# Performance work log

Hardware: AMD Instinct MI355X
Metric: run time of the kernel (lower is better)

Reference implementation:

```python
"""Hybrid bidirectional encoder trunk (DEPTH layers) applied to two request batches with shared weights.

Inputs:
  x_prompt (BATCH, SEQ, D_MODEL), x_sample (DEC_BATCH, DEC_SEQ, D_MODEL)
  per-layer stacked weights (leading axis DEPTH).
Outputs:
  (y_prompt (BATCH, SEQ, D_MODEL), y_sample (DEC_BATCH, DEC_SEQ, D_MODEL)).

Each layer (sandwich RMSNorm around each sub-layer):
  h = RMSNorm(x); z = h @ W_in  (one combined projection partitioned into
      attention q/k/v for 3 dilation head groups, short-conv B/C/h, and two gate logits)
  branch A: bidirectional dilated sliding-window attention (LongNet mixture of
      dilations (128,1),(512,4),(2048,16)), rotary on q/k, keys gathered by stride,
      group outputs combined per head slot weighted by softmax denominators, -> W_a
  branch B: y = W_c( B * conv3_centred( C * h_c ) )
  merge: sigmoid(g_a) * A + sigmoid(g_c) * B, then W_o; x += RMSNorm(.)
  channel mixer: x += RMSNorm( W_down relu(W_up RMSNorm(x))^2 )
"""
import jax, jax.numpy as jnp
from jax import lax
import numpy as np

D_MODEL = 1024
BATCH = 8
SEQ = 4096
DEPTH = 2
DEC_BATCH = 4
DEC_SEQ = 4096

HEAD_DIM = 64
HEADS_PER_GROUP = 4
WINDOWS = (128, 512, 2048)
DILATIONS = (1, 4, 16)
N_GROUPS = 3
RADII = tuple(w // (2 * r) for w, r in zip(WINDOWS, DILATIONS))
ATTN_QKV_WIDTH = N_GROUPS * HEADS_PER_GROUP * HEAD_DIM
ATTN_OUT_WIDTH = HEADS_PER_GROUP * HEAD_DIM
CONV_WIDTH = D_MODEL
CONV_KERNEL = 3
D_FF = 4 * D_MODEL
ROPE_THETA = 10000.0
NORM_EPS = 1e-6
NEG_INF = -1e30
SPLIT_SIZES = (ATTN_QKV_WIDTH, ATTN_QKV_WIDTH, ATTN_QKV_WIDTH,
               CONV_WIDTH, CONV_WIDTH, CONV_WIDTH, D_MODEL, D_MODEL)
IN_WIDTH = sum(SPLIT_SIZES)


def rms_norm(x, g):
    xf = x.astype(jnp.float32)
    y = xf * lax.rsqrt(jnp.mean(xf * xf, axis=-1, keepdims=True) + NORM_EPS)
    return (y * g.astype(jnp.float32)).astype(x.dtype)


def rope_tables(seq):
    inv = ROPE_THETA ** (-jnp.arange(0, HEAD_DIM, 2, dtype=jnp.float32) / HEAD_DIM)
    ang = jnp.arange(seq, dtype=jnp.float32)[:, None] * inv[None, :]
    ang = jnp.concatenate([ang, ang], axis=-1)
    return jnp.cos(ang), jnp.sin(ang)


def apply_rope(t, cos, sin):
    tf = t.astype(jnp.float32)
    half = HEAD_DIM // 2
    rot = jnp.concatenate([-tf[..., half:], tf[..., :half]], axis=-1)
    c = cos[None, :, None, None, :]
    s = sin[None, :, None, None, :]
    return (tf * c + rot * s).astype(t.dtype)


def dilated_window_attention(q, k, v, dilation, radius):
    """Each query i attends to keys i + dilation * j, |j| <= radius (bidirectional).
    q, k, v: [B, S, H, D]. Returns out [B, S, H, D] (float32) and lse [B, S, H].
    Positions are split into residue classes mod dilation (strided gather), then a
    banded block window of half-width `radius` is applied inside each class."""
    b, s, h, d = q.shape
    L = s // dilation
    blk = radius
    nblk = -(-L // blk)
    lp = nblk * blk

    def to_classes(t):
        return t.reshape(b, L, dilation, h, d)

    qc = jnp.pad(to_classes(q), ((0, 0), (0, lp - L), (0, 0), (0, 0), (0, 0)))
    kv_pad = ((0, 0), (blk, lp - L + blk), (0, 0), (0, 0), (0, 0))
    kc = jnp.pad(to_classes(k), kv_pad)
    vc = jnp.pad(to_classes(v), kv_pad)
    qb = qc.reshape(b, nblk, blk, dilation, h, d)
    kb = kc.reshape(b, nblk + 2, blk, dilation, h, d)
    vb = vc.reshape(b, nblk + 2, blk, dilation, h, d)
    kw = jnp.concatenate([kb[:, :-2], kb[:, 1:-1], kb[:, 2:]], axis=2)
    vw = jnp.concatenate([vb[:, :-2], vb[:, 1:-1], vb[:, 2:]], axis=2)

    scores = jnp.einsum('bnqrhd,bnkrhd->bnrhqk', qb, kw,
                        preferred_element_type=jnp.float32) * (d ** -0.5)
    q_pos = jnp.arange(nblk)[:, None] * blk + jnp.arange(blk)[None, :]
    k_pos = jnp.arange(nblk)[:, None] * blk - blk + jnp.arange(3 * blk)[None, :]
    kp = k_pos[:, None, :]
    valid = (jnp.abs(q_pos[:, :, None] - kp) <= radius) & (kp >= 0) & (kp < L)
    scores = jnp.where(valid[None, :, None, None], scores, NEG_INF)
    m = jnp.max(scores, axis=-1, keepdims=True)
    p = jnp.exp(scores - m)
    l = jnp.sum(p, axis=-1, keepdims=True)
    o = jnp.einsum('bnrhqk,bnkrhd->bnrhqd', p, vw.astype(jnp.float32)) / l
    lse = (m + jnp.log(l))[..., 0]
    o = jnp.transpose(o, (0, 1, 4, 2, 3, 5)).reshape(b, lp, dilation, h, d)[:, :L]
    lse = jnp.transpose(lse, (0, 1, 4, 2, 3)).reshape(b, lp, dilation, h)[:, :L]
    return o.reshape(b, s, h, d), lse.reshape(b, s, h)


def encoder_layer(x, g_mix_pre, g_mix_post, g_mlp_pre, g_mlp_post, w_in, w_attn_out,
                  conv_w, w_conv_out, w_out, w_up, w_down, cos, sin):
    b, s, _ = x.shape
    hn = rms_norm(x, g_mix_pre)
    z = hn @ w_in
    q, k, v, conv_b, conv_c, conv_h, gate_a, gate_c = jnp.split(
        z, np.cumsum(SPLIT_SIZES)[:-1].tolist(), axis=-1)

    grp = (b, s, N_GROUPS, HEADS_PER_GROUP, HEAD_DIM)
    q = apply_rope(q.reshape(grp), cos, sin)
    k = apply_rope(k.reshape(grp), cos, sin)
    v = v.reshape(grp)
    outs, lses = [], []
    for g in range(N_GROUPS):
        o_g, lse_g = dilated_window_attention(q[:, :, g], k[:, :, g], v[:, :, g],
                                              DILATIONS[g], RADII[g])
        outs.append(o_g)
        lses.append(lse_g)
    wts = jax.nn.softmax(jnp.stack(lses, axis=0), axis=0)
    attn = jnp.sum(wts[..., None] * jnp.stack(outs, axis=0), axis=0)
    y_a = attn.astype(x.dtype).reshape(b, s, ATTN_OUT_WIDTH) @ w_attn_out

    u = conv_c * conv_h
    up = jnp.pad(u, ((0, 0), (1, 1), (0, 0)))
    conv = up[:, :-2] * conv_w[0] + up[:, 1:-1] * conv_w[1] + up[:, 2:] * conv_w[2]
    y_c = (conv_b * conv) @ w_conv_out

    mixed = (jax.nn.sigmoid(gate_a) * y_a + jax.nn.sigmoid(gate_c) * y_c) @ w_out
    x = x + rms_norm(mixed, g_mix_post)

    hm = rms_norm(x, g_mlp_pre)
    f = jnp.square(jax.nn.relu(hm @ w_up)) @ w_down
    return x + rms_norm(f, g_mlp_post)


def run_trunk(x, g_mix_pre, g_mix_post, g_mlp_pre, g_mlp_post, w_in, w_attn_out,
              conv_w, w_conv_out, w_out, w_up, w_down):
    cos, sin = rope_tables(x.shape[1])
    for i in range(DEPTH):
        x = encoder_layer(x, g_mix_pre[i], g_mix_post[i], g_mlp_pre[i], g_mlp_post[i],
                          w_in[i], w_attn_out[i], conv_w[i], w_conv_out[i], w_out[i],
                          w_up[i], w_down[i], cos, sin)
    return x


def setup_inputs(seed: int = 0) -> dict:
    key = jax.random.key(seed)
    ks = jax.random.split(key, 16)
    f32 = jnp.float32

    def nrm(k, shape, scale):
        return jax.random.normal(k, shape, f32) * scale

    def gain(k):
        return 1.0 + 0.02 * jax.random.normal(k, (DEPTH, D_MODEL), f32)

    return {
        "x_prompt": jax.random.normal(ks[0], (BATCH, SEQ, D_MODEL), f32),
        "x_sample": jax.random.normal(ks[1], (DEC_BATCH, DEC_SEQ, D_MODEL), f32),
        "g_mix_pre": gain(ks[2]),
        "g_mix_post": gain(ks[3]),
        "g_mlp_pre": gain(ks[4]),
        "g_mlp_post": gain(ks[5]),
        "w_in": nrm(ks[6], (DEPTH, D_MODEL, IN_WIDTH), D_MODEL ** -0.5),
        "w_attn_out": nrm(ks[7], (DEPTH, ATTN_OUT_WIDTH, D_MODEL), ATTN_OUT_WIDTH ** -0.5),
        "conv_w": nrm(ks[8], (DEPTH, CONV_KERNEL, CONV_WIDTH), CONV_KERNEL ** -0.5),
        "w_conv_out": nrm(ks[9], (DEPTH, CONV_WIDTH, D_MODEL), CONV_WIDTH ** -0.5),
        "w_out": nrm(ks[10], (DEPTH, D_MODEL, D_MODEL), D_MODEL ** -0.5),
        "w_up": nrm(ks[11], (DEPTH, D_MODEL, D_FF), D_MODEL ** -0.5),
        "w_down": nrm(ks[12], (DEPTH, D_FF, D_MODEL), D_FF ** -0.5),
    }


def reference(x_prompt, x_sample, g_mix_pre, g_mix_post, g_mlp_pre, g_mlp_post, w_in,
              w_attn_out, conv_w, w_conv_out, w_out, w_up, w_down):
    y_prompt = run_trunk(x_prompt, g_mix_pre, g_mix_post, g_mlp_pre, g_mlp_post, w_in,
                         w_attn_out, conv_w, w_conv_out, w_out, w_up, w_down)
    y_sample = run_trunk(x_sample, g_mix_pre, g_mix_post, g_mlp_pre, g_mlp_post, w_in,
                         w_attn_out, conv_w, w_conv_out, w_out, w_up, w_down)
    return (y_prompt, y_sample)
```

## Files before the change

### kernel.hip

```cpp
#include <hip/hip_runtime.h>
#include <hip/hip_cooperative_groups.h>
#include <cstdio>
#include <cstdint>
namespace cg = cooperative_groups;
namespace pg8 {
#define PG8_LAS __attribute__((address_space(3)))
typedef unsigned short bf16_t;
typedef short bf16x8 __attribute__((ext_vector_type(8)));
typedef float f32x4 __attribute__((ext_vector_type(4)));
typedef unsigned u32x4 __attribute__((ext_vector_type(4)));
constexpr int BM = 256, BK = 64, HALF = 128, HTB = HALF * BK * 2  , STAGE_BYTES = 8 * HTB, NXCD = 8, WGM = 8;

__host__ __device__ __forceinline__ int lds_byte(int r, int c) { const int st = (r >> 4) * 2 + (c >> 5), rr = r & 15, cc = c & 31, ob = rr * 64 + cc * 2; return st * 1024 + (ob ^ (((ob >> 9) & 1) << 5)); }
__host__ __device__ __forceinline__ void stage_rc(int b, int& R, int& C) { const int st = b / 1024, sb = b % 1024, swz = sb ^ (((sb >> 9) & 1) << 5); R = (st >> 1) * 16 + swz / 64; C = (st & 1) * 32 + (swz % 64) / 2; }
__host__ __device__ __forceinline__ int perm32(int rho) { const int n = rho >> 4, i = rho & 15; return 8 * (i >> 2) + 4 * n + (i & 3); }

struct Unit { int pm, pn; };
struct Gemm { const bf16_t* A; const bf16_t* Bt; int M, N, K; };

struct StaticOrder {
    int nM, nN, nwg, G, c;
    __host__ __device__ void init(int M, int N, int G_, int c_) { nM = M / BM; nN = N / BM; nwg = nM * nN; G = G_; c = c_; }
    __host__ __device__ bool next(int i, Unit& u) const {
        const long L = (long)i * G + c; if (L >= nwg) return false;
// ... 185 lines not shown
            if constexpr (SP2) {
            PG8_LDB(B0, 0, 0); PG8_LDB(B1, 0, 1); PG8_SCHED; PG8_LDA(At, 0, 0); PG8_STAGE(PG8_SA(1, 1), a1 + hstep, voffA);
            PG8_WAIT_V(8); PG8_WAIT_L(0); PG8_BAR; PG8_MMA(0, 0, At, B0); PG8_MMA(0, 1, At, B1); PG8_BAR; PG8_SCHED;
            PG8_LDA(At, 0, 1); PG8_STAGE(PG8_SB(0, 0), b2, voffB); PG8_STAGE(PG8_SB(0, 1), b2 + hstep, voffB); PG8_STAGE(PG8_SA(0, 0), a2, voffA);
            PG8_WAIT_V(8); PG8_WAIT_L(0); PG8_BAR; PG8_MMA(1, 0, At, B0); PG8_MMA(1, 1, At, B1); PG8_BAR; PG8_SCHED;
            PG8_LDB(B0, 1, 0); PG8_LDB(B1, 1, 1); PG8_SCHED; PG8_LDA(At, 1, 0); PG8_STAGE(PG8_SA(0, 1), a2 + hstep, voffA);
            PG8_WAIT_V(8); PG8_WAIT_L(0); PG8_BAR; PG8_MMA(0, 0, At, B0); PG8_MMA(0, 1, At, B1); PG8_BAR; PG8_SCHED;
            PG8_LDA(At, 1, 1); PG8_STAGE(PG8_SB(1, 0), b3, voffB); PG8_STAGE(PG8_SB(1, 1), b3 + hstep, voffB); PG8_STAGE(PG8_SA(1, 0), a3, voffA);
            PG8_WAIT_V(8); PG8_WAIT_L(0); PG8_BAR; PG8_MMA(1, 0, At, B0); PG8_MMA(1, 1, At, B1); PG8_BAR; PG8_SCHED;
            } else {
            PG8_LDB(B0, 0, 0); PG8_SCHED; PG8_LDA(At, 0, 0); PG8_STAGE(PG8_SA(1, 1), a1 + hstep, voffA);
            PG8_WAIT_L(8); PG8_BAR; PG8_WAIT_L(0); PG8_MMA(0, 0, At, B0); PG8_BAR; PG8_SCHED;
            PG8_LDB(B1, 0, 1); PG8_STAGE(PG8_SB(0, 0), b2, voffB);
            PG8_BAR; PG8_WAIT_L(0); PG8_MMA(0, 1, At, B1); PG8_BAR;
            PG8_LDA(At, 0, 1); PG8_STAGE(PG8_SA(0, 0), a2, voffA);
            PG8_BAR; PG8_WAIT_L(0); PG8_MMA(1, 0, At, B0); PG8_BAR; PG8_SCHED;
            PG8_STAGE(PG8_SB(0, 1), b2 + hstep, voffB);
            PG8_WAIT_V(6); PG8_BAR; PG8_MMA(1, 1, At, B1); PG8_BAR;
            PG8_LDB(B0, 1, 0); PG8_SCHED; PG8_LDA(At, 1, 0); PG8_STAGE(PG8_SA(0, 1), a2 + hstep, voffA);
            PG8_WAIT_L(8); PG8_BAR; PG8_WAIT_L(0); PG8_MMA(0, 0, At, B0); PG8_BAR; PG8_SCHED;
            PG8_LDB(B1, 1, 1); PG8_STAGE(PG8_SB(1, 0), b3, voffB);
            PG8_BAR; PG8_WAIT_L(0); PG8_MMA(0, 1, At, B1); PG8_BAR;
            PG8_LDA(At, 1, 1); PG8_STAGE(PG8_SA(1, 0), a3, voffA);
            PG8_BAR; PG8_WAIT_L(0); PG8_MMA(1, 0, At, B0); PG8_BAR; PG8_SCHED;
            PG8_STAGE(PG8_SB(1, 1), b3 + hstep, voffB);
            PG8_WAIT_V(6); PG8_BAR; PG8_MMA(1, 1, At, B1); PG8_BAR;
            }
        }
        if constexpr (ALIGN_EPI) { if (wr == 0) PG8_BAR; }
        if constexpr (!Epi::AFTER_DRAIN) { E(acc, cur, wr, wc, fr, fq); S.done(cur); }
        if (!has_next) break;
#pragma unroll
        for (int a = 0; a < 2; ++a)
#pragma unroll
            for (int b = 0; b < 2; ++b)
#pragma unroll
                for (int m = 0; m < 4; ++m)
#pragma unroll
                    for (int n = 0; n < 2; ++n) acc[a][b][m][n] = (f32x4){0.f, 0.f, 0.f, 0.f};
        cur = nxt; cA = nA; cB = nB; ++ui;
        if constexpr (ALIGN_EPI) { if (wr == 1) PG8_BAR; }
    }
    PG8_WAIT_V(0);
    if constexpr (!ALIGN_EPI) { if (wr == 0) PG8_BAR; }
    PG8_BAR;
    if constexpr (Epi::AFTER_DRAIN) { E.fused(acc, cur, wr, wc, fr, fq, lds, wid, lane); S.done(cur); }
#undef PG8_SA
#undef PG8_SB
#undef PG8_STAGE
#undef PG8_LDA
#undef PG8_LDB
#undef PG8_MMA
#undef PG8_WAIT_V
#undef PG8_WAIT_L
#undef PG8_BAR
#undef PG8_SCHED
}
}

#define LAS __attribute__((address_space(3)))
typedef unsigned short bf16;
typedef unsigned v4u __attribute__((ext_vector_type(4)));
typedef unsigned v2u __attribute__((ext_vector_type(2)));
typedef float f32x4 __attribute__((ext_vector_type(4)));
typedef float f32x16 __attribute__((ext_vector_type(16)));
typedef short bf16x8 __attribute__((ext_vector_type(8)));
typedef short s16x4 __attribute__((ext_vector_type(4)));

constexpr int D = 1024, SEQ = 4096, NBATCH = 12, M = NBATCH * SEQ, INW = 7424, FF = 4096, DEPTH = 2, NPROMPT_ROWS = 8 * SEQ;
constexpr int CB = 4, MC = CB * SEQ, NCHUNK = NBATCH / CB;
constexpr int NWAVES = 8;
constexpr int LDS_BYTES = 147456;
constexpr float NORM_EPS = 1e-6f;
constexpr int ZQ = 0, ZK = 768, ZV = 1536, ZCB = 2304, ZCC = 3328, ZCH = 4352, ZGA = 5376, ZGC = 6400;

constexpr size_t WS_ROPE = 0;
constexpr size_t WS_RS = WS_ROPE + (size_t)SEQ * 32 * 8;
constexpr size_t WS_PART = WS_RS + (size_t)M * 4;
constexpr size_t WS_LSE = WS_PART + (size_t)MC * 16 * 4;
constexpr size_t WS_W = WS_LSE + (size_t)3 * MC * 4 * 4;
constexpr size_t LW_IN = 0, LW_A = LW_IN + (size_t)INW * D * 2, LW_C = LW_A + (size_t)D * 256 * 2, LW_O = LW_C + (size_t)D * D * 2,
                 LW_UP = LW_O + (size_t)D * D * 2, LW_DN = LW_UP + (size_t)FF * D * 2, LW_SIZE = LW_DN + (size_t)D * FF * 2;
constexpr size_t WS_XB = WS_W + DEPTH * LW_SIZE;
constexpr size_t WS_Z = WS_XB + (size_t)M * D * 2;
constexpr size_t WS_OG = WS_Z + (size_t)MC * INW * 2;
constexpr size_t WS_ATT = WS_OG + (size_t)3 * MC * 256 * 2;
constexpr size_t WS_RA = WS_ATT + (size_t)MC * 256 * 2;
constexpr size_t WS_RB = WS_RA + (size_t)MC * D * 2;
constexpr size_t WS_BAR = WS_RB + (size_t)MC * D * 2;
constexpr size_t WS_END = WS_BAR + 16384;
static_assert((size_t)MC * FF * 2 <= (size_t)MC * INW * 2, "H overlays Z");

__device__ __forceinline__ unsigned cvtpk(float lo, float hi) { unsigned r; asm volatile("v_cvt_pk_bf16_f32 %0, %1, %2" : "=v"(r) : "v"(lo), "v"(hi)); return r; }
__device__ __forceinline__ float blo(unsigned w) { return __uint_as_float(w << 16); }
__device__ __forceinline__ float bhi(unsigned w) { return __uint_as_float(w & 0xffff0000u); }
__device__ __forceinline__ float wave_sum(float v) {
#pragma unroll
    for (int o = 1; o < 64; o <<= 1) v += __shfl_xor(v, o);
    return v;
}
#define LDS_WAIT() asm volatile("s_waitcnt lgkmcnt(0)" ::: "memory")

struct Args { const float* in[13]; float* out; unsigned char* ws; };

__device__ __forceinline__ void p0_item(const float* W, int K, int N, bf16* WT, const float* gk, bool permqk, LAS float* scr, int item, int lane) {
    const int nblk = N / 32, kb = item / nblk, nb = item % nblk, k0 = 64 * kb, n0 = 32 * nb;
#pragma unroll 8
    for (int i = 0; i < 32; ++i) { const int kk = 2 * i + (lane >> 5); float w = W[(size_t)(k0 + kk) * N + n0 + (lane & 31)]; if (gk) w *= gk[k0 + kk]; scr[kk * 33 + (lane & 31)] = w; }
    LDS_WAIT(); asm volatile("" ::: "memory");
    const int c = lane & 7;
#pragma unroll
    for (int j = 0; j < 4; ++j) { const int n = (lane >> 3) + 8 * j; const LAS float* s = scr + (8 * c) * 33 + n;
        int nd = n0 + n;
        if (permqk && nd < 1536) { const int d = nd & 63; nd = (nd & ~63) + 8 * ((d & 31) >> 2) + 4 * (d >> 5) + (d & 3); }
        v4u o; o.x = cvtpk(s[0 * 33], s[1 * 33]); o.y = cvtpk(s[2 * 33], s[3 * 33]); o.z = cvtpk(s[4 * 33], s[5 * 33]); o.w = cvtpk(s[6 * 33], s[7 * 33]);
        *(v4u*)(WT + (size_t)nd * K + k0 + 8 * c) = o; }
    LDS_WAIT(); asm volatile("" ::: "memory");
}
__device__ __forceinline__ void sincos_d(double r, float& c, float& s) {
    const double r2 = r * r;
    double sp = 1.0 / 51090942171709440000.0;
    sp = sp * r2 - 1.0 / 121645100408832000.0; sp = sp * r2 + 1.0 / 355687428096000.0; sp = sp * r2 - 1.0 / 1307674368000.0; sp = sp * r2 + 1.0 / 6227020800.0;
    sp = sp * r2 - 1.0 / 39916800.0; sp = sp * r2 + 1.0 / 362880.0; sp = sp * r2 - 1.0 / 5040.0; sp = sp * r2 + 1.0 / 120.0; sp = sp * r2 - 1.0 / 6.0; sp = sp * r2 + 1.0;
    double cp = 1.0 / 1124000727777607680000.0;
    cp = cp * r2 - 1.0 / 2432902008176640000.0; cp = cp * r2 + 1.0 / 6402373705728000.0; cp = cp * r2 - 1.0 / 20922789888000.0; cp = cp * r2 + 1.0 / 87178291200.0;
    cp = cp * r2 - 1.0 / 479001600.0; cp = cp * r2 + 1.0 / 3628800.0; cp = cp * r2 - 1.0 / 40320.0; cp = cp * r2 + 1.0 / 720.0; cp = cp * r2 - 1.0 / 24.0; cp = cp * r2 + 0.5;
    s = (float)(sp * r); c = (float)(1.0 - cp * r2);
}
typedef const __attribute__((address_space(4))) Args* KArgs;
__device__ __forceinline__ void p0_prologue(KArgs ap, LAS unsigned char* lds, int blk, int G, int wave, int lane) {
    unsigned char* ws = ap->ws;
    LAS float* scr = (LAS float*)(lds + wave * 16384);
    const int gw = blk * NWAVES + wave, NGW = G * NWAVES;
    constexpr int I_IN = (D / 64) * (INW / 32), I_A = (256 / 64) * (D / 32), I_C = (D / 64) * (D / 32), I_O = I_C, I_UP = (D / 64) * (FF / 32), I_DN = (FF / 64) * (D / 32);
    constexpr int LAYER_ITEMS = I_IN + I_A + I_C + I_O + I_UP + I_DN;
    for (int it = gw; it < DEPTH * LAYER_ITEMS; it += NGW) {
        const int l = it / LAYER_ITEMS; int r = it % LAYER_ITEMS;
        unsigned char* wl = ws + WS_W + (size_t)l * LW_SIZE;
        if (r < I_IN) { p0_item(ap->in[6] + (size_t)l * D * INW, D, INW, (bf16*)(wl + LW_IN), ap->in[2] + l * D, true, scr, r, lane); continue; } r -= I_IN;
        if (r < I_A) { p0_item(ap->in[7] + (size_t)l * 256 * D, 256, D, (bf16*)(wl + LW_A), nullptr, false, scr, r, lane); continue; } r -= I_A;
        if (r < I_C) { p0_item(ap->in[9] + (size_t)l * D * D, D, D, (bf16*)(wl + LW_C), nullptr, false, scr, r, lane); continue; } r -= I_C;
        if (r < I_O) { p0_item(ap->in[10] + (size_t)l * D * D, D, D, (bf16*)(wl + LW_O), nullptr, false, scr, r, lane); continue; } r -= I_O;
        if (r < I_UP) { p0_item(ap->in[11] + (size_t)l * D * FF, D, FF, (bf16*)(wl + LW_UP), ap->in[4] + l * D, false, scr, r, lane); continue; } r -= I_UP;
        p0_item(ap->in[12] + (size_t)l * FF * D, FF, D, (bf16*)(wl + LW_DN), nullptr, false, scr, r, lane);
    }
    float* rope = (float*)(ws + WS_ROPE);
    for (int idx = blk * 512 + (int)threadIdx.x; idx < SEQ * 32; idx += G * 512) {
        const int pos = idx >> 5, i = idx & 31;
        const double inv = exp2(-(double)i * (13.287712379549449 / 32.0));
        const double ang = (double)pos * inv, k = rint(ang * 0.15915494309189535), r = ang - k * 6.283185307179586;
        float c, s; sincos_d(r, c, s); rope[2 * idx] = c; rope[2 * idx + 1] = s;
    }
    bf16* XB = (bf16*)(ws + WS_XB); float* RS = (float*)(ws + WS_RS);
    for (int row = gw; row < M; row += NGW) {
        const float* xr = row < NPROMPT_ROWS ? ap->in[0] + (size_t)row * D : ap->in[1] + (size_t)(row - NPROMPT_ROWS) * D;
        float ss = 0.f;
#pragma unroll
        for (int j = 0; j < 4; ++j) { const f32x4 v = *((const f32x4*)xr + lane + 64 * j); ss += (v[0] * v[0] + v[1] * v[1]) + (v[2] * v[2] + v[3] * v[3]);
            v2u o; o.x = cvtpk(v[0], v[1]); o.y = cvtpk(v[2], v[3]); *((v2u*)(XB + (size_t)row * D) + lane + 64 * j) = o; }
        ss = wave_sum(ss);
        if (lane == 0) RS[row] = 1.0f / sqrtf(ss * (1.0f / D) + NORM_EPS);
    }
}

__device__ __forceinline__ int crow(int r, int hi) { return (r & 3) + 8 * (r >> 2) + 4 * hi; }
__device__ __forceinline__ s16x4 vtr(const LAS unsigned char* p) { return __builtin_bit_cast(s16x4, __builtin_amdgcn_ds_read_tr16_b64_v4i16((LAS s16x4*)p)); }
__device__ __forceinline__ void attn_phase(LAS unsigned char* lds, const bf16* Zc, bf16* OG, float* LSE, int blk, int G, int wave, int lane) {
    constexpr int VST = 192;
    const int r32 = lane & 31, hi = lane >> 5;
    LAS unsigned char* vl = lds + wave * (32 * VST);
    const LAS unsigned char* vrd = vl + (4 * hi + ((lane & 15) >> 2)) * VST + ((lane >> 4) & 1) * 32 + (lane & 3) * 8;
    constexpr int NITEM = CB * 12 * 128;
    for (int item = blk * NWAVES + wave; item < NITEM; item += G * NWAVES) {
        const int sb = item & 127, gh = (item >> 7) % 12, bl = item / (128 * 12);
        const int g = gh >> 2, hh = gh & 3, sh = 2 * g, L = SEQ >> sh, nsb = 128 >> sh;
        const int c = sb / nsb, qb = sb % nsb, q0 = qb * 32;
        const size_t rowq = (size_t)bl * SEQ + ((size_t)(q0 + r32) << sh) + c;
        const bf16* qp = Zc + rowq * INW + ZQ + gh * 64 + 8 * hi;
        bf16x8 qf[4];
#pragma unroll
        for (int s = 0; s < 4; ++s) qf[s] = *(const bf16x8*)(qp + 16 * s);
        float m_run = -1e30f, l_run = 0.f; f32x16 o0, o1;
#pragma unroll
        for (int r = 0; r < 16; ++r) { o0[r] = 0.f; o1[r] = 0.f; }
        for (int t = 0; t < 5; ++t) {
            const int k0 = q0 - 64 + 32 * t; if (k0 < 0 || k0 >= L) continue;
            const size_t rowk = (size_t)bl * SEQ + ((size_t)(k0 + r32) << sh) + c;
            const bf16* kp = Zc + rowk * INW + ZK + gh * 64 + 8 * hi;
            bf16x8 kf[4];
#pragma unroll
            for (int s = 0; s < 4; ++s) kf[s] = *(const bf16x8*)(kp + 16 * s);
#pragma unroll
            for (int i = 0; i < 4; ++i) { const int id = lane + 64 * i, vr = id >> 3, ch = id & 7;
                const size_t rowv = (size_t)bl * SEQ + ((size_t)(k0 + vr) << sh) + c;
                const v4u v = *(const v4u*)(Zc + rowv * INW + ZV + gh * 64 + ch * 8);
                *(LAS v4u*)(vl + vr * VST + ch * 16) = v; }
            f32x16 p;
#pragma unroll
            for (int r = 0; r < 16; ++r) p[r] = 0.f;
#pragma unroll
            for (int s = 0; s < 4; ++s) p = __builtin_amdgcn_mfma_f32_32x32x16_bf16(kf[s], qf[s], p, 0, 0, 0);
            const int dq = q0 + r32 - k0;
            float mt = -1e30f;
#pragma unroll
            for (int r = 0; r < 16; ++r) { const int d = dq - crow(r, hi); const bool ok = (d <= 64) && (d >= -64); p[r] = ok ? p[r] : -1e30f; mt = fmaxf(mt, p[r]); }
            mt = fmaxf(mt, __shfl_xor(mt, 32));
            const float m_new = fmaxf(m_run, mt), alpha = __builtin_amdgcn_exp2f(m_run - m_new); m_run = m_new;
            float ls = 0.f;
#pragma unroll
            for (int r = 0; r < 16; ++r) { p[r] = __builtin_amdgcn_exp2f(p[r] - m_new); ls += p[r]; }
            l_run = l_run * alpha + ls;
#pragma unroll
            for (int r = 0; r < 16; ++r) { o0[r] *= alpha; o1[r] *= alpha; }
            v4u pw0, pw1;
            pw0.x = cvtpk(p[0], p[1]); pw0.y = cvtpk(p[2], p[3]); pw0.z = cvtpk(p[4], p[5]); pw0.w = cvtpk(p[6], p[7]);
            pw1.x = cvtpk(p[8], p[9]); pw1.y = cvtpk(p[10], p[11]); pw1.z = cvtpk(p[12], p[13]); pw1.w = cvtpk(p[14], p[15]);
            const bf16x8 pb0 = __builtin_bit_cast(bf16x8, pw0), pb1 = __builtin_bit_cast(bf16x8, pw1);
#pragma unroll
            for (int dt = 0; dt < 2; ++dt) {
#pragma unroll
                for (int s = 0; s < 2; ++s) {
                    const s16x4 lo = vtr(vrd + (16 * s) * VST + dt * 64), h8 = vtr(vrd + (16 * s + 8) * VST + dt * 64);
                    const bf16x8 af = (bf16x8){lo[0], lo[1], lo[2], lo[3], h8[0], h8[1], h8[2], h8[3]};
                    if (dt == 0) o0 = __builtin_amdgcn_mfma_f32_32x32x16_bf16(af, s == 0 ? pb0 : pb1, o0, 0, 0, 0);
                    else         o1 = __builtin_amdgcn_mfma_f32_32x32x16_bf16(af, s == 0 ? pb0 : pb1, o1, 0, 0, 0);
                }
            }
        }
        const float l_tot = l_run + __shfl_xor(l_run, 32), inv = 1.0f / l_tot;
        bf16* op = OG + ((size_t)g * MC + rowq) * 256 + hh * 64 + 4 * hi;
#pragma unroll
        for (int k = 0; k < 4; ++k) {
            v2u w0, w1;
            w0.x = cvtpk(o0[4 * k] * inv, o0[4 * k + 1] * inv); w0.y = cvtpk(o0[4 * k + 2] * inv, o0[4 * k + 3] * inv);
            w1.x = cvtpk(o1[4 * k] * inv, o1[4 * k + 1] * inv); w1.y = cvtpk(o1[4 * k + 2] * inv, o1[4 * k + 3] * inv);
            *(v2u*)(op + 8 * k) = w0; *(v2u*)(op + 32 + 8 * k) = w1;
        }
        if (hi == 0) LSE[((size_t)g * MC + rowq) * 4 + hh] = m_run + __builtin_amdgcn_logf(l_tot);
    }
}

__device__ __forceinline__ void loadu(const bf16* Zc, int row, int col, float (&u)[8]) {
    const v4u cc = *(const v4u*)(Zc + (size_t)row * INW + ZCC + col), hh = *(const v4u*)(Zc + (size_t)row * INW + ZCH + col);
    u[0] = blo(cc.x) * blo(hh.x); u[1] = bhi(cc.x) * bhi(hh.x); u[2] = blo(cc.y) * blo(hh.y); u[3] = bhi(cc.y) * bhi(hh.y);
    u[4] = blo(cc.z) * blo(hh.z); u[5] = bhi(cc.z) * bhi(hh.z); u[6] = blo(cc.w) * blo(hh.w); u[7] = bhi(cc.w) * bhi(hh.w);
}
__device__ __forceinline__ void combine_conv_phase(const bf16* Zc, const bf16* OG, const float* LSE, bf16* ATT, bf16* CBUF, const float* convw, int blk, int G) {
    int tid_ = threadIdx.x; asm volatile("" : "+v"(tid_));
    const int gt = blk * 512 + tid_, NT = G * 512;
    for (int idx = gt; idx < MC * 32; idx += NT) {
        const int row = idx >> 5, c8 = idx & 31, hh = c8 >> 3;
        const float l0 = LSE[((size_t)0 * MC + row) * 4 + hh], l1 = LSE[((size_t)1 * MC + row) * 4 + hh], l2 = LSE[((size_t)2 * MC + row) * 4 + hh];
        const float mx = fmaxf(l0, fmaxf(l1, l2));
        float w0 = __builtin_amdgcn_exp2f(l0 - mx), w1 = __builtin_amdgcn_exp2f(l1 - mx), w2 = __builtin_amdgcn_exp2f(l2 - mx);
        const float inv = 1.0f / (w0 + w1 + w2); w0 *= inv; w1 *= inv; w2 *= inv;
        const v4u a = *(const v4u*)(OG + ((size_t)0 * MC + row) * 256 + c8 * 8), b = *(const v4u*)(OG + ((size_t)1 * MC + row) * 256 + c8 * 8), c = *(const v4u*)(OG + ((size_t)2 * MC + row) * 256 + c8 * 8);
        v4u o;
        o.x = cvtpk(w0 * blo(a.x) + w1 * blo(b.x) + w2 * blo(c.x), w0 * bhi(a.x) + w1 * bhi(b.x) + w2 * bhi(c.x));
        o.y = cvtpk(w0 * blo(a.y) + w1 * blo(b.y) + w2 * blo(c.y), w0 * bhi(a.y) + w1 * bhi(b.y) + w2 * bhi(c.y));
        o.z = cvtpk(w0 * blo(a.z) + w1 * blo(b.z) + w2 * blo(c.z), w0 * bhi(a.z) + w1 * bhi(b.z) + w2 * bhi(c.z));
        o.w = cvtpk(w0 * blo(a.w) + w1 * blo(b.w) + w2 * blo(c.w), w0 * bhi(a.w) + w1 * bhi(b.w) + w2 * bhi(c.w));
        *(v4u*)(ATT + (size_t)row * 256 + c8 * 8) = o;
    }
    for (int idx = gt; idx < (MC / 16) * 128; idx += NT) {
        const int cg8 = idx & 127, rb = idx >> 7, col = cg8 * 8, t0 = rb * 16;
        float k0[8], k1[8], k2[8];
#pragma unroll
        for (int j = 0; j < 8; ++j) { k0[j] = convw[col + j]; k1[j] = convw[D + col + j]; k2[j] = convw[2 * D + col + j]; }
        float up[8], uc[8], un[8];
        if ((t0 & (SEQ - 1)) == 0) {
#pragma unroll
            for (int j = 0; j < 8; ++j) up[j] = 0.f;
        } else loadu(Zc, t0 - 1, col, up);
        loadu(Zc, t0, col, uc);
        for (int i = 0; i < 16; ++i) {
            const int row = t0 + i;
            if (((row + 1) & (SEQ - 1)) == 0) {
#pragma unroll
                for (int j = 0; j < 8; ++j) un[j] = 0.f;
            } else loadu(Zc, row + 1, col, un);
            const v4u bb = *(const v4u*)(Zc + (size_t)row * INW + ZCB + col);
            float cv[8];
#pragma unroll
            for (int j = 0; j < 8; ++j) cv[j] = up[j] * k0[j] + uc[j] * k1[j] + un[j] * k2[j];
            v4u o;
            o.x = cvtpk(blo(bb.x) * cv[0], bhi(bb.x) * cv[1]); o.y = cvtpk(blo(bb.y) * cv[2], bhi(bb.y) * cv[3]);
            o.z = cvtpk(blo(bb.z) * cv[4], bhi(bb.z) * cv[5]); o.w = cvtpk(blo(bb.w) * cv[6], bhi(bb.w) * cv[7]);
            *(v4u*)(CBUF + (size_t)row * D + col) = o;
#pragma unroll
            for (int j = 0; j < 8; ++j) { up[j] = uc[j]; uc[j] = un[j]; }
        }
    }
}

__device__ __forceinline__ void resid_norm_phase(const float* xi_a, const float* xi_b, int rowbase, const bf16* Y, const float* PART, const float* g, float* xo, bf16* XBc, float* RSc,
                                                 int blk, int G, int wave, int lane) {
    for (int lr = blk * NWAVES + wave; lr < MC; lr += G * NWAVES) {
        const int row = rowbase + lr;
        const f32x4* pp = (const f32x4*)(PART + (size_t)lr * 16);
        const f32x4 p0 = pp[0], p1 = pp[1], p2 = pp[2], p3 = pp[3];
        const float ssy = ((p0[0] + p0[1]) + (p0[2] + p0[3])) + ((p1[0] + p1[1]) + (p1[2] + p1[3])) + ((p2[0] + p2[1]) + (p2[2] + p2[3])) + ((p3[0] + p3[1]) + (p3[2] + p3[3]));
        const float rsy = 1.0f / sqrtf(ssy * (1.0f / D) + NORM_EPS);
        const float* xr = row < NPROMPT_ROWS ? xi_a + (size_t)row * D : xi_b + (size_t)(row - NPROMPT_ROWS) * D;
        float ss = 0.f;
#pragma unroll
        for (int j = 0; j < 4; ++j) {
            const f32x4 xv = *((const f32x4*)xr + lane + 64 * j), gv = *((const f32x4*)g + lane + 64 * j);
            const v2u yv = *((const v2u*)(Y + (size_t)lr * D) + lane + 64 * j);
            f32x4 o;
            o[0] = xv[0] + blo(yv.x) * rsy * gv[0]; o[1] = xv[1] + bhi(yv.x) * rsy * gv[1]; o[2] = xv[2] + blo(yv.y) * rsy * gv[2]; o[3] = xv[3] + bhi(yv.y) * rsy * gv[3];
            ss += (o[0] * o[0] + o[1] * o[1]) + (o[2] * o[2] + o[3] * o[3]);
            *((f32x4*)(xo + (size_t)row * D) + lane + 64 * j) = o;
            v2u w; w.x = cvtpk(o[0], o[1]); w.y = cvtpk(o[2], o[3]); *((v2u*)(XBc + (size_t)lr * D) + lane + 64 * j) = w;
        }
        ss = wave_sum(ss);
        if (lane == 0) RSc[lr] = 1.0f / sqrtf(ss * (1.0f / D) + NORM_EPS);
    }
}

#define XB_TMO      128
#define XB_XCNT(j)  (256  + 64 * (j))
#define XB_XSUB(j)  (1280 + 64 * (j))
#define XB_XGEN(j)  (2304 + 64 * (j))
#define XB_TOP      3328
#define XB_TOPGEN   3392
#define XCD_BAR_WORDS 3456
#define XB_SPIN_CAP (1u << 18)

__device__ __forceinline__ unsigned xb_ld(unsigned* p)              { return __hip_atomic_load(p, __ATOMIC_RELAXED, __HIP_MEMORY_SCOPE_AGENT); }
__device__ __forceinline__ unsigned xb_add(unsigned* p, unsigned v) { return __hip_atomic_fetch_add(p, v, __ATOMIC_RELAXED, __HIP_MEMORY_SCOPE_AGENT); }
__device__ __forceinline__ unsigned xb_xcc_id() { return (unsigned)__builtin_amdgcn_s_getreg((3 << 11) | 20) & 0xFu; }
#define XB_SPIN(cond, bar) do { unsigned _sp = 0; while (cond) { __builtin_amdgcn_s_sleep(1); \
    if ((++_sp & 255u) == 0u) { if (xb_ld(&(bar)[XB_TMO])) break; if (_sp > XB_SPIN_CAP) { atomicAdd(&(bar)[XB_TMO], 1u); break; } } } } while (0)

struct XcdBarrier {
    unsigned* bar; unsigned x;
    volatile LAS unsigned* st;
};

__device__ __forceinline__ XcdBarrier xcd_barrier_post(unsigned* bar, volatile LAS unsigned* st) {
    XcdBarrier b; b.bar = bar; b.x = xb_xcc_id(); b.st = st;
    if (threadIdx.x == 0) (void)xb_add(&bar[XB_XCNT(b.x)], 1u);
    return b;
}
__device__ __forceinline__ void xcd_barrier_complete(unsigned* bar, unsigned x, unsigned& nloc, unsigned& nx) {
    const unsigned G = gridDim.x * gridDim.y * gridDim.z;
    unsigned sum, cnt, mine, sp = 0u;
    for (;;) {
        sum = 0u; cnt = 0u; mine = 0u;
#pragma unroll
        for (unsigned j = 0; j < 16; ++j) { const unsigned c = xb_ld(&bar[XB_XCNT(j)]); sum += c; cnt += (c > 0u) ? 1u : 0u; mine = (j == x) ? c : mine; }
        if (sum == G) break;
        __builtin_amdgcn_s_sleep(1);
        if ((++sp & 255u) == 0u) { if (xb_ld(&bar[XB_TMO])) break; if (sp > XB_SPIN_CAP) { atomicAdd(&bar[XB_TMO], 1u); break; } }
    }
    nloc = mine > 0u ? mine : 1u; nx = cnt > 0u ? cnt : 1u;
}

__device__ __forceinline__ void xcd_barrier(const XcdBarrier& b) {
    asm volatile("s_waitcnt vmcnt(0)" ::: "memory");
    __syncthreads();
    if (threadIdx.x == 0) {
        unsigned* bar = b.bar;
        __builtin_amdgcn_s_waitcnt(0);
        unsigned nloc = b.st[0], nx = b.st[1];
        if (nloc == 0u) { xcd_barrier_complete(bar, b.x, nloc, nx); b.st[0] = nloc; b.st[1] = nx; }
        const unsigned old = xb_add(&bar[XB_XSUB(b.x)], 1u);
        const unsigned gen = old / nloc;
        if (old + 1u == (gen + 1u) * nloc) {
            __builtin_amdgcn_fence(__ATOMIC_RELEASE, "agent");
            asm volatile("s_waitcnt vmcnt(0)" ::: "memory");
            const unsigned og = xb_add(&bar[XB_TOP], 1u);
            const unsigned tg = og / nx;
            if (og + 1u == (tg + 1u) * nx) xb_add(&bar[XB_TOPGEN], 1u);
            else XB_SPIN(xb_ld(&bar[XB_TOPGEN]) == tg, bar);
            __builtin_amdgcn_fence(__ATOMIC_ACQUIRE, "agent");
            xb_add(&bar[XB_XGEN(b.x)], 1u);
            asm volatile("s_waitcnt vmcnt(0)" ::: "memory");
        } else {
            XB_SPIN(xb_ld(&bar[XB_XGEN(b.x)]) == gen, bar);
            __builtin_amdgcn_fence(__ATOMIC_ACQUIRE, "agent");
            asm volatile("s_waitcnt vmcnt(0)" ::: "memory");
        }
    }
    __syncthreads();
}

__device__ __forceinline__ KArgs kargs() { auto p = __builtin_amdgcn_kernarg_segment_ptr(); asm volatile("" : "+s"(p)); return (KArgs)p; }
#ifndef PHM
#define PHM 0xFFFF
#endif
#ifndef REP_GEMM
#define REP_GEMM 1
#endif
#ifndef REP_ATT
#define REP_ATT 1
#endif
#ifndef REP_CC
#define REP_CC 1
#endif
#ifndef REP_SYNC
#define REP_SYNC 0
#endif
__global__ void __launch_bounds__(NWAVES * 64, 2) fwd_megakernel(Args a_unused) {
    extern __shared__ __attribute__((aligned(16))) unsigned char lds_raw[];
    cg::grid_group grid = cg::this_grid();
    LAS unsigned char* lds = (LAS unsigned char*)lds_raw;
#define XSYNC1() do { XcdBarrier b_; b_.bar = (unsigned*)(kargs()->ws + WS_BAR); b_.x = xb_xcc_id(); b_.st = (volatile LAS unsigned*)(lds + 131072); xcd_barrier(b_); } while (0)
#define GSYNC() do { XSYNC1(); for (int rs_ = 0; rs_ < REP_SYNC; ++rs_) XSYNC1(); } while (0)
    if (threadIdx.x == 0) { ((volatile LAS unsigned*)(lds + 131072))[0] = 0u; ((volatile LAS unsigned*)(lds + 131072))[1] = 0u; }
    __syncthreads();
    (void)xcd_barrier_post((unsigned*)(kargs()->ws + WS_BAR), (volatile LAS unsigned*)(lds + 131072));
#define WAVE_LANE int tid_ = threadIdx.x; asm volatile("" : "+v"(tid_)); const int lane = tid_ & 63, wave = __builtin_amdgcn_readfirstlane(tid_ >> 6)
#define BLK_G int blk = blockIdx.x, G = gridDim.x; asm volatile("" : "+s"(blk), "+s"(G))
#define WPTR(l, off) ((const bf16*)(ws + WS_W + (size_t)(l) * LW_SIZE + (off)))
    if constexpr ((PHM & 1) != 0) { WAVE_LANE; BLK_G; KArgs a = kargs(); p0_prologue(a, lds, blk, G, wave, lane); }
    grid.sync();

    for (int l = 0; l < DEPTH; ++l) {
        for (int ch = 0; ch < NCHUNK; ++ch) {
            for (int rep_ = 0; rep_ < REP_GEMM; ++rep_) if constexpr ((PHM & 2) != 0) {
                BLK_G; KArgs A = kargs(); unsigned char* ws = A->ws; const int rowbase = ch * MC;
                pg8::Gemm g{(const bf16*)(ws + WS_XB) + (size_t)rowbase * D, WPTR(l, LW_IN), MC, INW, D}; pg8::StaticOrder S; S.init(MC, INW, G, blk);
                pg8::EpiIn E{(bf16*)(ws + WS_Z), (const float*)(ws + WS_RS) + rowbase, (const float*)(ws + WS_ROPE), INW};
                pg8::gemm_phase<pg8::EpiIn, pg8::StaticOrder, true, true>(lds, g, S, E);
            }
            GSYNC();
            for (int rep_ = 0; rep_ < REP_ATT; ++rep_) if constexpr ((PHM & 4) != 0) { WAVE_LANE; BLK_G; KArgs A = kargs(); unsigned char* ws = A->ws;
                attn_phase(lds, (const bf16*)(ws + WS_Z), (bf16*)(ws + WS_OG), (float*)(ws + WS_LSE), blk, G, wave, lane); }
            GSYNC();
            for (int rep_ = 0; rep_ < REP_CC; ++rep_) if constexpr ((PHM & 8) != 0) { BLK_G; KArgs A = kargs(); unsigned char* ws = A->ws;
                combine_conv_phase((const bf16*)(ws + WS_Z), (const bf16*)(ws + WS_OG), (const float*)(ws + WS_LSE), (bf16*)(ws + WS_ATT), (bf16*)(ws + WS_RA), A->in[8] + (size_t)l * 3 * D, blk, G); }
            GSYNC();
            for (int rep_ = 0; rep_ < REP_GEMM; ++rep_) {
            if constexpr ((PHM & 16) != 0) {
                BLK_G; KArgs A = kargs(); unsigned char* ws = A->ws;
                pg8::Gemm g{(const bf16*)(ws + WS_ATT), WPTR(l, LW_A), MC, D, 256}; pg8::StaticOrder S; S.init(MC, D, G, blk);
                pg8::EpiGate<false> E{(const bf16*)(ws + WS_Z) + ZGA, INW, (bf16*)(ws + WS_RB), D};
                pg8::gemm_phase<pg8::EpiGate<false>, pg8::StaticOrder, true, true>(lds, g, S, E);
            }
            if constexpr ((PHM & 32) != 0) {
                BLK_G; KArgs A = kargs(); unsigned char* ws = A->ws;
                pg8::Gemm g{(const bf16*)(ws + WS_RA), WPTR(l, LW_C), MC, D, D}; pg8::StaticOrder S; S.init(MC, D, G, blk);
                pg8::EpiGate<true> E{(const bf16*)(ws + WS_Z) + ZGC, INW, (bf16*)(ws + WS_RB), D};
                pg8::gemm_phase<pg8::EpiGate<true>, pg8::StaticOrder, true, true>(lds, g, S, E);
            }
            }
            GSYNC();
            for (int rep_ = 0; rep_ < REP_GEMM; ++rep_) if constexpr ((PHM & 64) != 0) {
                BLK_G; KArgs A = kargs(); unsigned char* ws = A->ws;
                pg8::Gemm g{(const bf16*)(ws + WS_RB), WPTR(l, LW_O), MC, D, D}; pg8::StaticOrder S; S.init(MC, D, G, blk);
                pg8::EpiSq E{(bf16*)(ws + WS_RA), D, (float*)(ws + WS_PART)};
                pg8::gemm_phase<pg8::EpiSq, pg8::StaticOrder, true, true>(lds, g, S, E);
            }
            GSYNC();
            if constexpr ((PHM & 128) != 0) { WAVE_LANE; BLK_G; KArgs A = kargs(); unsigned char* ws = A->ws; const int rowbase = ch * MC; float* out = A->out;
                const float* xa = l == 0 ? A->in[0] : out; const float* xb = l == 0 ? A->in[1] : out + (size_t)NPROMPT_ROWS * D;
                resid_norm_phase(xa, xb, rowbase, (const bf16*)(ws + WS_RA), (const float*)(ws + WS_PART), A->in[3] + l * D, out, (bf16*)(ws + WS_XB) + (size_t)rowbase * D, (float*)(ws + WS_RS) + rowbase,
                                 blk, G, wave, lane); }
            GSYNC();
            for (int rep_ = 0; rep_ < REP_GEMM; ++rep_) if constexpr ((PHM & 256) != 0) {
                BLK_G; KArgs A = kargs(); unsigned char* ws = A->ws; const int rowbase = ch * MC;
                pg8::Gemm g{(const bf16*)(ws + WS_XB) + (size_t)rowbase * D, WPTR(l, LW_UP), MC, FF, D}; pg8::StaticOrder S; S.init(MC, FF, G, blk);
                pg8::EpiUp E{(bf16*)(ws + WS_Z), FF, (const float*)(ws + WS_RS) + rowbase};
                pg8::gemm_phase<pg8::EpiUp, pg8::StaticOrder, true, true>(lds, g, S, E);
            }
            GSYNC();
            for (int rep_ = 0; rep_ < REP_GEMM; ++rep_) if constexpr ((PHM & 512) != 0) {
                BLK_G; KArgs A = kargs(); unsigned char* ws = A->ws;
                pg8::Gemm g{(const bf16*)(ws + WS_Z), WPTR(l, LW_DN), MC, D, FF}; pg8::StaticOrder S; S.init(MC, D, G, blk);
                pg8::EpiSq E{(bf16*)(ws + WS_RA), D, (float*)(ws + WS_PART)};
                pg8::gemm_phase<pg8::EpiSq, pg8::StaticOrder, true, true>(lds, g, S, E);
            }
            GSYNC();
            if constexpr ((PHM & 1024) != 0) { WAVE_LANE; BLK_G; KArgs A = kargs(); unsigned char* ws = A->ws; const int rowbase = ch * MC; float* out = A->out;
                resid_norm_phase(out, out + (size_t)NPROMPT_ROWS * D, rowbase, (const bf16*)(ws + WS_RA), (const float*)(ws + WS_PART), A->in[5] + l * D, out, (bf16*)(ws + WS_XB) + (size_t)rowbase * D, (float*)(ws + WS_RS) + rowbase,
                                 blk, G, wave, lane); }
        }
    }
}

extern "C" void kernel_launch(void* const* d_in, const int* in_sizes, int n_in, void* d_out, int out_size, void* d_ws, size_t ws_size, hipStream_t stream) {
    static int grid = 0;
    if (grid == 0) {
        if (n_in != 13 || out_size != M * D || ws_size < WS_END) { fprintf(stderr, "kernel_launch: unexpected shapes / workspace (%d inputs, out %d, ws %zu < %zu)\n", n_in, out_size, ws_size, (size_t)WS_END); grid = -1; return; }
        int dev = 0, cus = 0, per_cu = 0;
        (void)hipGetDevice(&dev); (void)hipDeviceGetAttribute(&cus, hipDeviceAttributeMultiprocessorCount, dev);
        (void)hipFuncSetAttribute((const void*)fwd_megakernel, hipFuncAttributeMaxDynamicSharedMemorySize, LDS_BYTES);
        if (hipOccupancyMaxActiveBlocksPerMultiprocessor(&per_cu, (const void*)fwd_megakernel, NWAVES * 64, LDS_BYTES) != hipSuccess || per_cu < 1) per_cu = 1;
        (void)hipGetLastError();
        grid = cus * per_cu;
        if (grid <= 0) grid = 256;
    }
    if (grid < 0) return;
    Args a{};
    for (int i = 0; i < 13; ++i) a.in[i] = (const float*)d_in[i];
    a.out = (float*)d_out; a.ws = (unsigned char*)d_ws;
    (void)hipMemsetAsync((unsigned char*)d_ws + WS_BAR, 0, 16384, stream);
    void* args[] = {&a};
    hipError_t e = hipLaunchCooperativeKernel((const void*)fwd_megakernel, dim3(grid), dim3(NWAVES * 64), args, LDS_BYTES, stream);
    if (e != hipSuccess) fprintf(stderr, "cooperative launch failed: %s (grid %d)\n", hipGetErrorString(e), grid);
}
```

Baseline: 4.899 ms.

## Carry residual stream in bf16 workspace, write fp32 only at final layer

The residual/norm phases no longer read and write the fp32 residual stream in the output buffer between sub-layers. The bf16 normalized-input buffer now doubles as the residual carrier, and fp32 output is written only after the last layer. Row loops are unrolled four-wide to batch loads and hide latency, and the gain vector is hoisted out of the loop. This cuts global memory traffic in the memory-bound phases, but rounds the residual to bf16 at every sub-layer, which loses precision relative to the fp32 reference.

```diff
diff --git a/kernel.hip b/kernel.hip
--- a/kernel.hip
+++ b/kernel.hip
@@ -361,14 +361,21 @@
         float c, s; sincos_d(r, c, s); rope[2 * idx] = c; rope[2 * idx + 1] = s;
     }
     bf16* XB = (bf16*)(ws + WS_XB); float* RS = (float*)(ws + WS_RS);
-    for (int row = gw; row < M; row += NGW) {
-        const float* xr = row < NPROMPT_ROWS ? ap->in[0] + (size_t)row * D : ap->in[1] + (size_t)(row - NPROMPT_ROWS) * D;
-        float ss = 0.f;
-#pragma unroll
-        for (int j = 0; j < 4; ++j) { const f32x4 v = *((const f32x4*)xr + lane + 64 * j); ss += (v[0] * v[0] + v[1] * v[1]) + (v[2] * v[2] + v[3] * v[3]);
-            v2u o; o.x = cvtpk(v[0], v[1]); o.y = cvtpk(v[2], v[3]); *((v2u*)(XB + (size_t)row * D) + lane + 64 * j) = o; }
-        ss = wave_sum(ss);
-        if (lane == 0) RS[row] = 1.0f / sqrtf(ss * (1.0f / D) + NORM_EPS);
+    for (int row0 = gw; row0 < M; row0 += 4 * NGW) {
+        f32x4 v[4][4];
+#pragma unroll
+        for (int u = 0; u < 4; ++u) { const int row = row0 + u * NGW; if (row < M) {
+            const float* xr = row < NPROMPT_ROWS ? ap->in[0] + (size_t)row * D : ap->in[1] + (size_t)(row - NPROMPT_ROWS) * D;
+#pragma unroll
+            for (int j = 0; j < 4; ++j) v[u][j] = *((const f32x4*)xr + lane + 64 * j); } }
+#pragma unroll
+        for (int u = 0; u < 4; ++u) { const int row = row0 + u * NGW; if (row < M) {
+            float ss = 0.f;
+#pragma unroll
+            for (int j = 0; j < 4; ++j) { const f32x4 t = v[u][j]; ss += (t[0] * t[0] + t[1] * t[1]) + (t[2] * t[2] + t[3] * t[3]);
+                v2u o; o.x = cvtpk(t[0], t[1]); o.y = cvtpk(t[2], t[3]); *((v2u*)(XB + (size_t)row * D) + lane + 64 * j) = o; }
+            ss = wave_sum(ss);
+            if (lane == 0) RS[row] = 1.0f / sqrtf(ss * (1.0f / D) + NORM_EPS); } }
     }
 }
 
@@ -502,28 +509,48 @@
     }
 }
 
+template <bool SRC_F32, bool DST_F32>
 __device__ __forceinline__ void resid_norm_phase(const float* xi_a, const float* xi_b, int rowbase, const bf16* Y, const float* PART, const float* g, float* xo, bf16* XBc, float* RSc,
                                                  int blk, int G, int wave, int lane) {
-    for (int lr = blk * NWAVES + wave; lr < MC; lr += G * NWAVES) {
-        const int row = rowbase + lr;
-        const f32x4* pp = (const f32x4*)(PART + (size_t)lr * 16);
-        const f32x4 p0 = pp[0], p1 = pp[1], p2 = pp[2], p3 = pp[3];
-        const float ssy = ((p0[0] + p0[1]) + (p0[2] + p0[3])) + ((p1[0] + p1[1]) + (p1[2] + p1[3])) + ((p2[0] + p2[1]) + (p2[2] + p2[3])) + ((p3[0] + p3[1]) + (p3[2] + p3[3]));
-        const float rsy = 1.0f / sqrtf(ssy * (1.0f / D) + NORM_EPS);
-        const float* xr = row < NPROMPT_ROWS ? xi_a + (size_t)row * D : xi_b + (size_t)(row - NPROMPT_ROWS) * D;
-        float ss = 0.f;
-#pragma unroll
-        for (int j = 0; j < 4; ++j) {
-            const f32x4 xv = *((const f32x4*)xr + lane + 64 * j), gv = *((const f32x4*)g + lane + 64 * j);
-            const v2u yv = *((const v2u*)(Y + (size_t)lr * D) + lane + 64 * j);
-            f32x4 o;
-            o[0] = xv[0] + blo(yv.x) * rsy * gv[0]; o[1] = xv[1] + bhi(yv.x) * rsy * gv[1]; o[2] = xv[2] + blo(yv.y) * rsy * gv[2]; o[3] = xv[3] + bhi(yv.y) * rsy * gv[3];
-            ss += (o[0] * o[0] + o[1] * o[1]) + (o[2] * o[2] + o[3] * o[3]);
-            *((f32x4*)(xo + (size_t)row * D) + lane + 64 * j) = o;
-            v2u w; w.x = cvtpk(o[0], o[1]); w.y = cvtpk(o[2], o[3]); *((v2u*)(XBc + (size_t)lr * D) + lane + 64 * j) = w;
-        }
-        ss = wave_sum(ss);
-        if (lane == 0) RSc[lr] = 1.0f / sqrtf(ss * (1.0f / D) + NORM_EPS);
+    constexpr int RU = 4;
+    const int NGW = G * NWAVES;
+    f32x4 gv[4];
+#pragma unroll
+    for (int j = 0; j < 4; ++j) gv[j] = *((const f32x4*)g + lane + 64 * j);
+    for (int lr0 = blk * NWAVES + wave; lr0 < MC; lr0 += RU * NGW) {
+        f32x4 xv[RU][4]; v2u yv[RU][4]; f32x4 pv[RU][4];
+#pragma unroll
+        for (int u = 0; u < RU; ++u) {
+            const int lr = lr0 + u * NGW; if (lr < MC) {
+                const int row = rowbase + lr;
+                const float* xr = row < NPROMPT_ROWS ? xi_a + (size_t)row * D : xi_b + (size_t)(row - NPROMPT_ROWS) * D;
+#pragma unroll
+                for (int j = 0; j < 4; ++j) {
+                    if (SRC_F32) xv[u][j] = *((const f32x4*)xr + lane + 64 * j);
+                    else { const v2u t = *((const v2u*)(XBc + (size_t)lr * D) + lane + 64 * j); xv[u][j] = (f32x4){blo(t.x), bhi(t.x), blo(t.y), bhi(t.y)}; }
+                    yv[u][j] = *((const v2u*)(Y + (size_t)lr * D) + lane + 64 * j); pv[u][j] = *((const f32x4*)(PART + (size_t)lr * 16) + j); }
+            }
+        }
+#pragma unroll
+        for (int u = 0; u < RU; ++u) {
+            const int lr = lr0 + u * NGW; if (lr < MC) {
+                const int row = rowbase + lr;
+                const f32x4 p0 = pv[u][0], p1 = pv[u][1], p2 = pv[u][2], p3 = pv[u][3];
+                const float ssy = ((p0[0] + p0[1]) + (p0[2] + p0[3])) + ((p1[0] + p1[1]) + (p1[2] + p1[3])) + ((p2[0] + p2[1]) + (p2[2] + p2[3])) + ((p3[0] + p3[1]) + (p3[2] + p3[3]));
+                const float rsy = 1.0f / sqrtf(ssy * (1.0f / D) + NORM_EPS);
+                float ss = 0.f;
+#pragma unroll
+                for (int j = 0; j < 4; ++j) {
+                    const f32x4 x4 = xv[u][j]; const v2u y2 = yv[u][j];
+                    f32x4 o;
+                    o[0] = x4[0] + blo(y2.x) * rsy * gv[j][0]; o[1] = x4[1] + bhi(y2.x) * rsy * gv[j][1]; o[2] = x4[2] + blo(y2.y) * rsy * gv[j][2]; o[3] = x4[3] + bhi(y2.y) * rsy * gv[j][3];
+                    if (DST_F32) *((f32x4*)(xo + (size_t)row * D) + lane + 64 * j) = o;
+                    else { v2u w; w.x = cvtpk(o[0], o[1]); w.y = cvtpk(o[2], o[3]); *((v2u*)(XBc + (size_t)lr * D) + lane + 64 * j) = w;
+                        const float r0 = blo(w.x), r1 = bhi(w.x), r2 = blo(w.y), r3 = bhi(w.y); ss += (r0 * r0 + r1 * r1) + (r2 * r2 + r3 * r3); }
+                }
+                if (!DST_F32) { ss = wave_sum(ss); if (lane == 0) RSc[lr] = 1.0f / sqrtf(ss * (1.0f / D) + NORM_EPS); }
+            }
+        }
     }
 }
 
@@ -663,10 +690,9 @@
                 pg8::gemm_phase<pg8::EpiSq, pg8::StaticOrder, true, true>(lds, g, S, E);
             }
             GSYNC();
-            if constexpr ((PHM & 128) != 0) { WAVE_LANE; BLK_G; KArgs A = kargs(); unsigned char* ws = A->ws; const int rowbase = ch * MC; float* out = A->out;
-                const float* xa = l == 0 ? A->in[0] : out; const float* xb = l == 0 ? A->in[1] : out + (size_t)NPROMPT_ROWS * D;
-                resid_norm_phase(xa, xb, rowbase, (const bf16*)(ws + WS_RA), (const float*)(ws + WS_PART), A->in[3] + l * D, out, (bf16*)(ws + WS_XB) + (size_t)rowbase * D, (float*)(ws + WS_RS) + rowbase,
-                                 blk, G, wave, lane); }
+            if constexpr ((PHM & 128) != 0) { WAVE_LANE; BLK_G; KArgs A = kargs(); unsigned char* ws = A->ws; const int rowbase = ch * MC;
+                if (l == 0) resid_norm_phase<true, false>(A->in[0], A->in[1], rowbase, (const bf16*)(ws + WS_RA), (const float*)(ws + WS_PART), A->in[3] + l * D, nullptr, (bf16*)(ws + WS_XB) + (size_t)rowbase * D, (float*)(ws + WS_RS) + rowbase, blk, G, wave, lane);
+                else        resid_norm_phase<false, false>(nullptr, nullptr, rowbase, (const bf16*)(ws + WS_RA), (const float*)(ws + WS_PART), A->in[3] + l * D, nullptr, (bf16*)(ws + WS_XB) + (size_t)rowbase * D, (float*)(ws + WS_RS) + rowbase, blk, G, wave, lane); }
             GSYNC();
             for (int rep_ = 0; rep_ < REP_GEMM; ++rep_) if constexpr ((PHM & 256) != 0) {
                 BLK_G; KArgs A = kargs(); unsigned char* ws = A->ws; const int rowbase = ch * MC;
@@ -682,9 +708,9 @@
                 pg8::gemm_phase<pg8::EpiSq, pg8::StaticOrder, true, true>(lds, g, S, E);
             }
             GSYNC();
-            if constexpr ((PHM & 1024) != 0) { WAVE_LANE; BLK_G; KArgs A = kargs(); unsigned char* ws = A->ws; const int rowbase = ch * MC; float* out = A->out;
-                resid_norm_phase(out, out + (size_t)NPROMPT_ROWS * D, rowbase, (const bf16*)(ws + WS_RA), (const float*)(ws + WS_PART), A->in[5] + l * D, out, (bf16*)(ws + WS_XB) + (size_t)rowbase * D, (float*)(ws + WS_RS) + rowbase,
-                                 blk, G, wave, lane); }
+            if constexpr ((PHM & 1024) != 0) { WAVE_LANE; BLK_G; KArgs A = kargs(); unsigned char* ws = A->ws; const int rowbase = ch * MC;
+                if (l == DEPTH - 1) resid_norm_phase<false, true>(nullptr, nullptr, rowbase, (const bf16*)(ws + WS_RA), (const float*)(ws + WS_PART), A->in[5] + l * D, A->out, (bf16*)(ws + WS_XB) + (size_t)rowbase * D, (float*)(ws + WS_RS) + rowbase, blk, G, wave, lane);
+                else                resid_norm_phase<false, false>(nullptr, nullptr, rowbase, (const bf16*)(ws + WS_RA), (const float*)(ws + WS_PART), A->in[5] + l * D, nullptr, (bf16*)(ws + WS_XB) + (size_t)rowbase * D, (float*)(ws + WS_RS) + rowbase, blk, G, wave, lane); }
         }
     }
 }
```

Result: faster. 4.647 ms (-5.1%).
